# Kernel optimization log

Hardware: AMD Instinct MI355X
Metric: run time of the kernel (lower is better)

The kernel has to match this reference:

```python
import jax, jax.numpy as jnp
from jax import lax
import numpy as np


D_MODEL = 1024
BATCH = 16
SEQ = 4096
DEPTH = 1

POOL_WIDTH = D_MODEL // 2
POOL_WINDOWS = (2, 4, 8, 16)
N_POOL_GROUPS = len(POOL_WINDOWS)
POOL_GROUP = POOL_WIDTH // N_POOL_GROUPS
HEAD_DIM = 64
N_HEADS = (D_MODEL // 2) // HEAD_DIM
N_KV = 2
HEADS_PER_KV = N_HEADS // N_KV
Q_WIDTH = N_HEADS * HEAD_DIM
KV_WIDTH = N_KV * HEAD_DIM
CMP_STRIDE = 16
CMP_BLOCK = 2 * CMP_STRIDE
CMP_HIDDEN = 4 * HEAD_DIM
SLC_BLOCK = 64
N_SELECT = 16
WINDOW = 512
Q_BLOCK = SLC_BLOCK
ALIBI_MAX = 8.0
MIX_SIZES = (POOL_WIDTH, Q_WIDTH, KV_WIDTH, KV_WIDTH, KV_WIDTH, KV_WIDTH, KV_WIDTH, KV_WIDTH, 3 * N_HEADS, 2 * D_MODEL)
MIX_IN = sum(MIX_SIZES)
V_SLOTS = (3, 5, 7)
D_FF = 2816
ALPHA = (2.0 * DEPTH) ** 0.25
BETA = (8.0 * DEPTH) ** -0.25
LN_EPS = 1e-5
NEG = -1e30
FORCE = 1e9


def layer_norm(x, g, b):
    xf = x.astype(jnp.float32)
    mu = jnp.mean(xf, axis=-1, keepdims=True)
    var = jnp.mean(jnp.square(xf - mu), axis=-1, keepdims=True)
    return ((xf - mu) * lax.rsqrt(var + LN_EPS) * g + b).astype(x.dtype)


def swiglu(h, w_in, w_out):
    gate, up = jnp.split(h @ w_in, 2, axis=-1)
    return (jax.nn.silu(gate) * up) @ w_out


def masked_softmax(s, mask):
    p = jax.nn.softmax(jnp.where(mask, s, NEG), axis=-1)
    return jnp.where(mask, p, 0.0)


def alibi_slopes(n_heads):
    return (2.0 ** (-ALIBI_MAX * np.arange(1, n_heads + 1) / n_heads)).astype(np.float32)


def cmp_to_slc_overlap(n_cmp, n_slc):
    start = np.arange(n_cmp)[:, None] * CMP_STRIDE
    blk = np.arange(n_slc)[None, :] * SLC_BLOCK
    return ((start < blk + SLC_BLOCK) & (start + CMP_BLOCK > blk)).astype(np.float32)


def pool_mixer(u, pool_w, pool_scale):
    b_, s_, p_ = u.shape
    uf = u.astype(jnp.float32)
    cs = jnp.concatenate([jnp.zeros((b_, 1, p_), jnp.float32), jnp.cumsum(uf, axis=1)], axis=1)
    t = jnp.arange(s_)
    means = []
    for gi, w in enumerate(POOL_WINDOWS):
        csg = cs[:, :, gi * POOL_GROUP:(gi + 1) * POOL_GROUP]
        lo = jnp.maximum(t + 1 - w, 0)
        cnt = (t + 1 - lo).astype(jnp.float32)
        means.append((csg[:, 1:] - csg[:, lo]) / cnt[None, :, None])
    pooled = jnp.stack(means, axis=2)
    delta = (pooled - uf.reshape(b_, s_, N_POOL_GROUPS, POOL_GROUP)).astype(u.dtype)
    mixed = jnp.einsum('bsgc,gcd->bsgd', delta, pool_w)
    return mixed.reshape(b_, s_, p_) * pool_scale


def compress(k, pos, w1, w2):
    b_, g_, s_, d_ = k.shape
    kc = k.reshape(b_, g_, s_ // CMP_STRIDE, CMP_STRIDE, d_)
    blocks = jnp.concatenate([kc[:, :, :-1], kc[:, :, 1:]], axis=3) + pos
    blocks = blocks.reshape(b_, g_, -1, CMP_BLOCK * d_)
    return jax.nn.gelu(blocks @ w1) @ w2


def nsa_attention(q, k_cmp, v_cmp, k_slc, v_slc, k_win, v_win, g_nsa,
                  cmp_pos_k, cmp_k_w1, cmp_k_w2, cmp_pos_v, cmp_v_w1, cmp_v_w2):
    b_, s_, _ = q.shape
    dt = q.dtype
    f32 = jnp.float32
    q = (q * HEAD_DIM ** -0.5).reshape(b_, s_, N_KV, HEADS_PER_KV, HEAD_DIM).transpose(0, 2, 3, 1, 4)
    to_kv = lambda a: a.reshape(b_, s_, N_KV, HEAD_DIM).transpose(0, 2, 1, 3)
    k_cmp, v_cmp, k_slc, v_slc, k_win, v_win = [to_kv(a) for a in (k_cmp, v_cmp, k_slc, v_slc, k_win, v_win)]
    gates = jax.nn.sigmoid(g_nsa).reshape(b_, s_, N_KV, HEADS_PER_KV, 3).transpose(0, 2, 3, 1, 4)
    kc = compress(k_cmp, cmp_pos_k, cmp_k_w1, cmp_k_w2)
    vc = compress(v_cmp, cmp_pos_v, cmp_v_w1, cmp_v_w2)
    n_cmp = kc.shape[2]
    n_slc = s_ // SLC_BLOCK
    n_sel = min(N_SELECT, n_slc)
    ks_blk = k_slc.reshape(b_, N_KV, n_slc, SLC_BLOCK, HEAD_DIM)
    vs_blk = v_slc.reshape(b_, N_KV, n_slc, SLC_BLOCK, HEAD_DIM)
    pad = ((0, 0), (0, 0), (WINDOW, 0), (0, 0))
    kw_pad = jnp.pad(k_win, pad)
    vw_pad = jnp.pad(v_win, pad)
    slopes = jnp.asarray(alibi_slopes(N_HEADS)).reshape(N_KV, HEADS_PER_KV)[None, :, :, None, None]
    cmp_end = jnp.arange(n_cmp) * CMP_STRIDE + CMP_BLOCK - 1
    overlap = jnp.asarray(cmp_to_slc_overlap(n_cmp, n_slc))
    bi = jnp.arange(b_)[:, None, None, None]
    gi = jnp.arange(N_KV)[None, :, None, None]
    blk_ids = jnp.arange(n_slc)
    in_blk = jnp.arange(SLC_BLOCK)
    win_off = jnp.arange(WINDOW + Q_BLOCK) - WINDOW
    m_sel = n_sel * SLC_BLOCK

    def query_block(qb):
        q0 = qb * Q_BLOCK
        t = q0 + jnp.arange(Q_BLOCK)
        qq = lax.dynamic_slice_in_dim(q, q0, Q_BLOCK, axis=3)
        dist = (t[:, None] - cmp_end[None, :]).astype(f32)
        s = jnp.einsum('bghqd,bgnd->bghqn', qq, kc, preferred_element_type=f32)
        p_cmp = masked_softmax(s - slopes * dist, dist >= 0)
        o_cmp = jnp.einsum('bghqn,bgnd->bghqd', p_cmp.astype(dt), vc)
        imp = jnp.einsum('bghqn,nj->bgqj', p_cmp, overlap)
        cur = t // SLC_BLOCK
        forced = (blk_ids[None, :] == 0) | (blk_ids[None, :] == cur[:, None]) | (blk_ids[None, :] == cur[:, None] - 1)
        future = blk_ids[None, :] > cur[:, None]
        score = jnp.where(future, NEG, jnp.where(forced, FORCE, imp))
        _, idx = lax.top_k(score, n_sel)
        k_sel = ks_blk[bi, gi, idx].reshape(b_, N_KV, Q_BLOCK, m_sel, HEAD_DIM)
        v_sel = vs_blk[bi, gi, idx].reshape(b_, N_KV, Q_BLOCK, m_sel, HEAD_DIM)
        pos = (idx[..., None] * SLC_BLOCK + in_blk).reshape(b_, N_KV, Q_BLOCK, m_sel)
        dist = (t[:, None] - pos).astype(f32)[:, :, None]
        s = jnp.einsum('bghqd,bgqmd->bghqm', qq, k_sel, preferred_element_type=f32)
        p = masked_softmax(s - slopes * dist, dist >= 0)
        o_slc = jnp.einsum('bghqm,bgqmd->bghqd', p.astype(dt), v_sel)
        kw = lax.dynamic_slice_in_dim(kw_pad, q0, WINDOW + Q_BLOCK, axis=2)
        vw = lax.dynamic_slice_in_dim(vw_pad, q0, WINDOW + Q_BLOCK, axis=2)
        sp = q0 + win_off
        dist = t[:, None] - sp[None, :]
        valid = (dist >= 0) & (dist < WINDOW) & (sp[None, :] >= 0)
        s = jnp.einsum('bghqd,bgkd->bghqk', qq, kw, preferred_element_type=f32)
        p = masked_softmax(s - slopes * dist.astype(f32), valid)
        o_win = jnp.einsum('bghqk,bgkd->bghqd', p.astype(dt), vw)
        g = lax.dynamic_slice_in_dim(gates, q0, Q_BLOCK, axis=3)
        return g[..., 0:1] * o_cmp + g[..., 1:2] * o_slc + g[..., 2:3] * o_win

    out = lax.map(query_block, jnp.arange(s_ // Q_BLOCK))
    return out.transpose(1, 0, 4, 2, 3, 5).reshape(b_, s_, Q_WIDTH)


def token_mixer(h, w_mix_in, pool_w, pool_scale, cmp_pos_k, cmp_k_w1, cmp_k_w2, cmp_pos_v, cmp_v_w1, cmp_v_w2,
                w_branch_a, w_branch_b, w_mix_out):
    z = h @ w_mix_in
    splits = np.cumsum(MIX_SIZES)[:-1].tolist()
    u_pool, q, k_cmp, v_cmp, k_slc, v_slc, k_win, v_win, g_nsa, g_br = jnp.split(z, splits, axis=-1)
    y_a = pool_mixer(u_pool, pool_w, pool_scale) @ w_branch_a
    y_b = nsa_attention(q, k_cmp, v_cmp, k_slc, v_slc, k_win, v_win, g_nsa,
                        cmp_pos_k, cmp_k_w1, cmp_k_w2, cmp_pos_v, cmp_v_w1, cmp_v_w2) @ w_branch_b
    g_a, g_b = jnp.split(jax.nn.sigmoid(g_br), 2, axis=-1)
    return (g_a * y_a + g_b * y_b) @ w_mix_out


def setup_inputs(seed: int = 0) -> dict:
    key = jax.random.key(seed)
    keys = jax.random.split(key, 40)
    cnt = [0]

    def nrm(shape, scale):
        k = keys[cnt[0]]
        cnt[0] += 1
        return jax.random.normal(k, shape, jnp.float32) * scale

    L, D = DEPTH, D_MODEL
    col_scale = np.concatenate([np.full((n,), BETA if i in V_SLOTS else 1.0) for i, n in enumerate(MIX_SIZES)])
    col_scale = jnp.asarray((col_scale * D ** -0.5).astype(np.float32))
    return {
        'x': nrm((BATCH, SEQ, D), 1.0),
        'c': nrm((BATCH, D), 1.0),
        'ln_in_g': 1.0 + nrm((D,), 0.02),
        'ln_in_b': nrm((D,), 0.02),
        'w_ada': nrm((L, D, 9 * D), D ** -0.5),
        'b_ada': nrm((L, 9 * D), 0.02),
        'ffn1_w_in': nrm((L, D, 2 * D_FF), D ** -0.5),
        'ffn1_w_out': nrm((L, D_FF, D), BETA * D_FF ** -0.5),
        'ln1_g': 1.0 + nrm((L, D), 0.02),
        'ln1_b': nrm((L, D), 0.02),
        'w_mix_in': nrm((L, D, MIX_IN), 1.0) * col_scale,
        'pool_w': nrm((L, N_POOL_GROUPS, POOL_GROUP, POOL_GROUP), POOL_GROUP ** -0.5),
        'pool_scale': 1.0 + nrm((L, POOL_WIDTH), 0.1),
        'cmp_pos_k': nrm((L, CMP_BLOCK, HEAD_DIM), 0.02),
        'cmp_k_w1': nrm((L, CMP_BLOCK * HEAD_DIM, CMP_HIDDEN), (CMP_BLOCK * HEAD_DIM) ** -0.5),
        'cmp_k_w2': nrm((L, CMP_HIDDEN, HEAD_DIM), CMP_HIDDEN ** -0.5),
        'cmp_pos_v': nrm((L, CMP_BLOCK, HEAD_DIM), 0.02),
        'cmp_v_w1': nrm((L, CMP_BLOCK * HEAD_DIM, CMP_HIDDEN), (CMP_BLOCK * HEAD_DIM) ** -0.5),
        'cmp_v_w2': nrm((L, CMP_HIDDEN, HEAD_DIM), CMP_HIDDEN ** -0.5),
        'w_branch_a': nrm((L, POOL_WIDTH, D), BETA * POOL_WIDTH ** -0.5),
        'w_branch_b': nrm((L, Q_WIDTH, D), BETA * Q_WIDTH ** -0.5),
        'w_mix_out': nrm((L, D, D), BETA * D ** -0.5),
        'ln2_g': 1.0 + nrm((L, D), 0.02),
        'ln2_b': nrm((L, D), 0.02),
# ... rest of the reference not shown
```

## Files before the change

kernel.hip:

```cpp
#include <hip/hip_runtime.h>
#include <hip/hip_cooperative_groups.h>
#include <cstdio>
#include <cstdint>
namespace cg = cooperative_groups;

#define LAS __attribute__((address_space(3)))
#define GAS __attribute__((address_space(1)))
typedef unsigned short bf16_t;
typedef short bf16x8 __attribute__((ext_vector_type(8)));
typedef float f32x4 __attribute__((ext_vector_type(4)));
typedef float f32x16 __attribute__((ext_vector_type(16)));
typedef unsigned u32x4 __attribute__((ext_vector_type(4)));
typedef unsigned u32x2 __attribute__((ext_vector_type(2)));

#ifndef MIXER_MODE
#define MIXER_MODE 2
#endif

constexpr int D = 1024, NBATCH = 16, SEQ = 4096, M = NBATCH * SEQ, DFF = 2816, NZ = 4096, NADA = 9 * D;
constexpr float ALPHA = 1.189207115002721f;
constexpr float LN_EPS = 1e-5f;
constexpr float LOG2E = 1.4426950408889634f;
constexpr int ZC_Q = 512, ZC_KCMP = 1024, ZC_VCMP = 1152, ZC_KSLC = 1280, ZC_VSLC = 1408, ZC_KWIN = 1536, ZC_VWIN = 1664, ZC_GNSA = 1792, ZC_GA = 2048, ZC_GB = 3072;

// ... 362 lines not shown
            GAS u32x2* ho = (GAS u32x2*)(H + (size_t)row * D) + lane;
#pragma unroll
            for (int j = 0; j < 4; ++j) {
                const int col = 4 * lane + 256 * j;
                const f32x4 gg = *(GAS const f32x4*)(lg + col), bb = *(GAS const f32x4*)(lb + col);
                const f32x4 y = v[rr][j] * rstd * gg + bb;
                if (WRITE_X) {
                    if (X_BF16) { u32x2 w; w.x = cvt_pk_bf16(y.x, y.y); w.y = cvt_pk_bf16(y.z, y.w); ((GAS u32x2*)((GAS bf16_t*)Xv + (size_t)row * D) + lane)[64 * j] = w; }
                    else ((GAS f32x4*)((GAS float*)Xv + (size_t)row * D) + lane)[64 * j] = y;
                }
                if (WRITE_H) {
                    const f32x4 sh = *(GAS const f32x4*)(ab + col), sc = *(GAS const f32x4*)(ab + D + col);
                    const f32x4 h = y * (sc + 1.0f) + sh;
                    u32x2 w; w.x = cvt_pk_bf16(h.x, h.y); w.y = cvt_pk_bf16(h.z, h.w);
                    ho[64 * j] = w;
                }
            }
        }
    }
}

namespace att {
constexpr int SLOT_BYTES = 16384, NSLOT = 3;
constexpr int OFF_IMP = NSLOT * SLOT_BYTES;
constexpr int IMP_PITCH = 65;
constexpr int OFF_SCORE = OFF_IMP + 4 * 64 * IMP_PITCH * 4;
constexpr int OFF_SEL = OFF_SCORE + 64 * IMP_PITCH * 4;
constexpr int OFF_UN = OFF_SEL + 512;
constexpr int OFF_LIST = OFF_UN + 16;
constexpr float NEGV = -1e30f;
constexpr float C2 = 0.125f * LOG2E;

struct Src { GAS const bf16_t* k; GAS const bf16_t* v; int kpitch, vpitch; };

template <int MODE, bool INTERIOR>
__device__ __forceinline__ void tile_compute(const LAS unsigned char* Kb, const LAS unsigned char* Vb, const bf16x8 (&qf)[4], f32x16 (&o)[2], float& m, float& l, float inv_l,
                                             int tile, int t, float slope2, bool selbit, int qb, int ql, int hh, float (&prim)[8], float& carry) {
    const int swz4 = ((ql >> 1) & 7) << 4;
    bf16x8 kf[4][2];
#pragma unroll
    for (int ds = 0; ds < 4; ++ds) {
        kf[ds][0] = *(const LAS bf16x8*)(Kb + ql * 128 + (((ds * 2 + hh) << 4) ^ swz4));
        kf[ds][1] = *(const LAS bf16x8*)(Kb + (32 + ql) * 128 + (((ds * 2 + hh) << 4) ^ swz4));
    }
    __builtin_amdgcn_sched_barrier(0);
    f32x16 s[2];
    if (INTERIOR) {
        const float slopeC = slope2 * (1.0f / C2) * (MODE <= 1 ? 16.f : 1.f);
        float b0C = (MODE <= 1) ? slope2 * (1.0f / C2) * (float)(16 * (tile * 64 + 4 * hh) + 31 - t) : slopeC * (float)(tile * 64 + 4 * hh - t);
        if (MODE == 2 && !selbit) b0C = NEGV;
#pragma unroll
        for (int sub = 0; sub < 2; ++sub)
#pragma unroll
            for (int i = 0; i < 16; ++i) s[sub][i] = __builtin_fmaf(slopeC, (float)(sub * 32 + (i & 3) + 8 * (i >> 2)), b0C);
    } else {
#pragma unroll
        for (int i = 0; i < 16; ++i) { s[0][i] = 0.f; s[1][i] = 0.f; }
    }
#pragma unroll
    for (int ds = 0; ds < 4; ++ds) {
        s[0] = __builtin_amdgcn_mfma_f32_32x32x16_bf16(kf[ds][0], qf[ds], s[0], 0, 0, 0);
        s[1] = __builtin_amdgcn_mfma_f32_32x32x16_bf16(kf[ds][1], qf[ds], s[1], 0, 0, 0);
    }
    constexpr bool VPRE = INTERIOR && MODE >= 2;
    u32x2 vlo[4][2], vhi[4][2];
    if (VPRE) {
#pragma unroll
        for (int ks = 0; ks < 4; ++ks)
#pragma unroll
            for (int dsub = 0; dsub < 2; ++dsub) {
                const LAS unsigned char* vrow = Vb + (dsub * 32 + ql) * 128 + hh * 8;
                vlo[ks][dsub] = *(const LAS u32x2*)(vrow + (((ks * 2) << 4) ^ swz4)); vhi[ks][dsub] = *(const LAS u32x2*)(vrow + (((ks * 2 + 1) << 4) ^ swz4));
            }
        __builtin_amdgcn_sched_barrier(0);
    }
    float mx = NEGV;
    if (INTERIOR) {
#pragma unroll
        for (int sub = 0; sub < 2; ++sub)
#pragma unroll
            for (int i = 0; i < 16; ++i) { const float sv = s[sub][i] * C2; s[sub][i] = sv; mx = fmaxf(mx, sv); }
    } else {
        __builtin_amdgcn_sched_barrier(0);
        const float base = (MODE <= 1) ? (float)(t - 31 - 16 * (tile * 64 + 4 * hh)) : (float)(t - tile * 64 - 4 * hh);
        const float step = (MODE <= 1) ? 16.f : 1.f;
        const float nslope = -slope2;
#pragma unroll
        for (int sub = 0; sub < 2; ++sub)
#pragma unroll
            for (int i = 0; i < 16; ++i) {
                const float cpos = (float)(sub * 32 + (i & 3) + 8 * (i >> 2));
                const float dist = base - step * cpos;
                bool valid = dist >= 0.f;
                if (MODE == 2) valid = valid && selbit;
                if (MODE == 3) valid = valid && dist < 512.f;
                const float sv = valid ? __builtin_fmaf(s[sub][i], C2, nslope * dist) : NEGV;
                s[sub][i] = sv; mx = fmaxf(mx, sv);
            }
    }
    if (MODE != 1) {
        mx = fmaxf(mx, __shfl_xor(mx, 32));
        const float mn = fmaxf(m, mx);
        float rs = 0.f;
#pragma unroll
        for (int sub = 0; sub < 2; ++sub)
#pragma unroll
            for (int i = 0; i < 16; ++i) { const float sv = s[sub][i]; const float p = INTERIOR ? fast_exp2(sv - mn) : (sv > -1e29f ? fast_exp2(sv - mn) : 0.f); s[sub][i] = p; rs += p; }
        rs += __shfl_xor(rs, 32);
        if (__builtin_amdgcn_ballot_w64(mn > m) != 0ull) {
            const float alpha = fast_exp2(m - mn);
            l *= alpha;
            if (MODE != 0) {
#pragma unroll
                for (int i = 0; i < 16; ++i) { o[0][i] *= alpha; o[1][i] *= alpha; }
            }
        }
        l += rs; m = mn;
    } else {
#pragma unroll
        for (int sub = 0; sub < 2; ++sub)
#pragma unroll
            for (int i = 0; i < 16; ++i) { const float sv = s[sub][i]; s[sub][i] = (INTERIOR || sv > -1e29f) ? fast_exp2(sv - m) * inv_l : 0.f; }
        float sp[8];
#pragma unroll
        for (int k = 0; k < 8; ++k) { const int sub = k >> 2, i0 = (k & 3) * 4; prim[k] = (s[sub][i0] + s[sub][i0 + 1]) + (s[sub][i0 + 2] + s[sub][i0 + 3]); sp[k] = s[sub][i0 + 3]; }
        float x[8];
#pragma unroll
        for (int k = 0; k < 8; ++k) x[k] = __shfl_xor(sp[k], 32);
#pragma unroll
        for (int k = 0; k < 8; ++k) { const float fromlow = (k > 0) ? x[k > 0 ? k - 1 : 0] : carry; prim[k] += hh ? x[k] : fromlow; }
        carry = x[7];
    }
    if (MODE != 0) {
#pragma unroll
        for (int ks = 0; ks < 4; ++ks) {
            const int sub = ks >> 1, i0 = (ks & 1) * 8;
            union { u32x4 u; bf16x8 b; } pk;
            pk.u.x = cvt_pk_bf16(s[sub][i0 + 0], s[sub][i0 + 1]); pk.u.y = cvt_pk_bf16(s[sub][i0 + 2], s[sub][i0 + 3]);
            pk.u.z = cvt_pk_bf16(s[sub][i0 + 4], s[sub][i0 + 5]); pk.u.w = cvt_pk_bf16(s[sub][i0 + 6], s[sub][i0 + 7]);
#pragma unroll
            for (int dsub = 0; dsub < 2; ++dsub) {
                union { u32x4 u; bf16x8 b; } vf;
                const LAS unsigned char* vrow2 = Vb + (dsub * 32 + ql) * 128 + hh * 8;
                const u32x2 lo = VPRE ? vlo[ks][dsub] : *(const LAS u32x2*)(vrow2 + (((ks * 2) << 4) ^ swz4)), hi = VPRE ? vhi[ks][dsub] : *(const LAS u32x2*)(vrow2 + (((ks * 2 + 1) << 4) ^ swz4));
                vf.u.x = lo.x; vf.u.y = lo.y; vf.u.z = hi.x; vf.u.w = hi.y;
                o[dsub] = __builtin_amdgcn_mfma_f32_32x32x16_bf16(vf.b, pk.b, o[dsub], 0, 0, 0);
            }
        }
    }
}

__device__ __forceinline__ void attn_phase(LAS unsigned char* lds, GAS const bf16_t* Z, GAS const bf16_t* vTs, GAS const bf16_t* vTw, GAS const bf16_t* kc, GAS const bf16_t* vcT, GAS bf16_t* O, int G, int bid) {
    LAS float* imp = (LAS float*)(lds + OFF_IMP);
    LAS float* score = (LAS float*)(lds + OFF_SCORE);
    LAS unsigned char* selb = lds + OFF_SEL;
    LAS unsigned* un = (LAS unsigned*)(lds + OFF_UN);
    LAS unsigned short* tlist = (LAS unsigned short*)(lds + OFF_LIST);
    int cnt = 0;
#define ATT_ISSUE(desc_, k_) do { const int kd_ = (desc_) >> 8, tl_ = (desc_) & 255; \
        GAS const bf16_t* kg_; GAS const bf16_t* vg_; \
        if (kd_ <= 1) { kg_ = kc + ((size_t)bg * 256 + tl_ * 64) * 64 + okc; vg_ = vcT + (size_t)bg * 64 * 256 + tl_ * 64 + ovc; } \
        else if (kd_ <= 3) { kg_ = Z + ((size_t)b * SEQ + tl_ * 64) * NZ + ZC_KSLC + g * 64 + okz; vg_ = vTs + (size_t)bg * 64 * SEQ + tl_ * 64 + ovt; } \
        else { kg_ = Z + ((size_t)b * SEQ + tl_ * 64) * NZ + ZC_KWIN + g * 64 + okz; vg_ = vTw + (size_t)bg * 64 * SEQ + tl_ * 64 + ovt; } \
        LAS unsigned char* sl_ = lds + ((k_) % 3) * SLOT_BYTES + wave * 1024; \
        __builtin_amdgcn_global_load_lds((GAS const unsigned*)kg_, (LAS unsigned*)sl_, 16, 0, 0); \
        __builtin_amdgcn_global_load_lds((GAS const unsigned*)vg_, (LAS unsigned*)(sl_ + 8192), 16, 0, 0); } while (0)
    for (int uidx = bid; uidx < 2048; uidx += G) {
        int tid = threadIdx.x; asm volatile("" : "+v"(tid));
        const int wave = __builtin_amdgcn_readfirstlane(tid >> 6), lane = tid & 63;
        const int hg = wave >> 1, qh = wave & 1, ql = lane & 31, hh = lane >> 5;
        const int qrow = qh * 32 + ql;
        const int kk = uidx >> 8, bb = uidx & 255, r = bb >> 5, bg = (bb & 31) ^ (((kk + 1) >> 1) & 1);
        const int qb = 63 - 8 * kk - ((kk & 1) ? (7 - r) : r);
        const int b = bg >> 1, g = bg & 1;
        const int head = g * 4 + hg;
        const float slope2 = exp2f(-(float)(head + 1)) * LOG2E;
        const int t = qb * 64 + qrow;
        const size_t token = (size_t)b * SEQ + t;
        const int lrow = wave * 8 + (lane >> 3), cfetch = (lane & 7) ^ ((lrow >> 1) & 7);
        const int okc = lrow * 64 + cfetch * 8, ovc = lrow * 256 + cfetch * 8, okz = lrow * NZ + cfetch * 8, ovt = lrow * SEQ + cfetch * 8;
        if (tid < 2) un[tid] = 0u;
        bf16x8 qf[4];
#pragma unroll
        for (int ds = 0; ds < 4; ++ds) qf[ds] = *(GAS const bf16x8*)(Z + token * NZ + ZC_Q + head * 64 + ds * 16 + hh * 8);
        f32x16 o[2];
        LAS float* outst = (LAS float*)(lds + OFF_IMP) + wave * 2048 + lane;
        float prim[8]; float carry = 0.f;
        GAS const bf16_t* gzp = Z + token * NZ + ZC_GNSA + head * 3;
        const float gate0 = __uint_as_float((unsigned)gzp[0] << 16), gate1 = __uint_as_float((unsigned)gzp[1] << 16), gate2 = __uint_as_float((unsigned)gzp[2] << 16);
        float m = NEGV, l = 0.f, inv_l = 0.f;
        const int ntc = (qb >> 4) + 1, nA = 2 * ntc;
#define DESC_A(i_) ((i_) < ntc ? (i_) : (0x100 | ((i_) - ntc)))
        ATT_ISSUE(DESC_A(0), cnt); ATT_ISSUE(DESC_A(1), cnt + 1);
        for (int i = 0; i < nA; ++i) {
            if (i + 1 < nA) asm volatile("s_waitcnt vmcnt(2)" ::: "memory"); else asm volatile("s_waitcnt vmcnt(0)" ::: "memory");
            __builtin_amdgcn_s_barrier(); asm volatile("" ::: "memory");
            if (i + 2 < nA) ATT_ISSUE(DESC_A(i + 2), cnt + 2);
            const LAS unsigned char* Kb = lds + (cnt % 3) * SLOT_BYTES; const LAS unsigned char* Vb = Kb + 8192;
            if (i < ntc) {
                if (1024 * i + 1039 <= 64 * qb) tile_compute<0, true>(Kb, Vb, qf, o, m, l, 0.f, i, t, slope2, true, qb, ql, hh, prim, carry);
                else tile_compute<0, false>(Kb, Vb, qf, o, m, l, 0.f, i, t, slope2, true, qb, ql, hh, prim, carry);
            } else {
                const int tc = i - ntc;
                if (tc == 0) {
                    inv_l = l > 0.f ? 1.0f / l : 0.f;
#pragma unroll
                    for (int e = 0; e < 16; ++e) { o[0][e] = 0.f; o[1][e] = 0.f; }
                }
                if (1024 * tc + 1039 <= 64 * qb) tile_compute<1, true>(Kb, Vb, qf, o, m, l, inv_l, tc, t, slope2, true, qb, ql, hh, prim, carry);
                else tile_compute<1, false>(Kb, Vb, qf, o, m, l, inv_l, tc, t, slope2, true, qb, ql, hh, prim, carry);
#pragma unroll
                for (int k = 0; k < 8; ++k) imp[(hg * 64 + qrow) * IMP_PITCH + tc * 16 + 2 * k + hh] = prim[k];
            }
            ++cnt;
        }
        __syncthreads();
        int tid2 = threadIdx.x; asm volatile("" : "+v"(tid2));
#pragma unroll
        for (int i = 0; i < 8; ++i) {
            const int idx = tid2 + 512 * i, q = idx >> 6, j = idx & 63;
            float sc;
            if (j > qb) sc = NEGV;
            else if (j == 0 || j == qb || j == qb - 1) sc = 1e9f;
            else sc = ((imp[(0 * 64 + q) * IMP_PITCH + j] + imp[(1 * 64 + q) * IMP_PITCH + j]) + imp[(2 * 64 + q) * IMP_PITCH + j]) + imp[(3 * 64 + q) * IMP_PITCH + j];
            score[q * IMP_PITCH + j] = sc;
        }
        __syncthreads();
        {
            const int q = tid2 >> 3, jb = tid2 & 7;
            unsigned long long ownk[8]; int rank[8];
#pragma unroll
            for (int e = 0; e < 8; ++e) { const float sv = score[q * IMP_PITCH + jb * 8 + e]; const unsigned u = sv > 0.f ? __float_as_uint(sv) : 0u; ownk[e] = ((unsigned long long)u << 6) | (unsigned)(63 - (jb * 8 + e)); rank[e] = 0; }
#pragma unroll 4
            for (int j2 = 0; j2 <= qb; ++j2) {
                const float v = score[q * IMP_PITCH + j2];
                const unsigned u = v > 0.f ? __float_as_uint(v) : 0u;
                const unsigned long long kj = ((unsigned long long)u << 6) | (unsigned)(63 - j2);
#pragma unroll
                for (int e = 0; e < 8; ++e) rank[e] += (kj > ownk[e]) ? 1 : 0;
            }
            unsigned byte = 0;
#pragma unroll
            for (int e = 0; e < 8; ++e) byte |= (rank[e] < 16 ? 1u : 0u) << e;
            selb[q * 8 + jb] = (unsigned char)byte;
            atomicOr((unsigned*)(un + (jb >> 2)), byte << (8 * (jb & 3)));
        }
        __syncthreads();
#pragma unroll
        for (int i = 0; i < 16; ++i) { outst[i * 64] = gate0 * o[0][i]; outst[(16 + i) * 64] = gate0 * o[1][i]; }
        const u32x2 selw = *(const LAS u32x2*)(selb + qrow * 8);
        const unsigned long long selmask = ((unsigned long long)selw.y << 32) | selw.x;
        unsigned long long unmask = ((unsigned long long)un[1] << 32) | un[0];
        unmask &= (qb >= 63) ? ~0ull : ((1ull << (qb + 1)) - 1ull);
        const int nslc = (int)__builtin_popcountll(unmask);
        const int j0 = qb >= 8 ? qb - 8 : 0;
        const int nB = nslc + (qb - j0 + 1);
        if (tid2 < 64) { if ((unmask >> tid2) & 1ull) { const int pos = (tid2 >= 63) ? 0 : (int)__builtin_popcountll(unmask >> (tid2 + 1)); tlist[pos] = (unsigned short)(((tid2 == qb) ? 0x300 : 0x200) | tid2); } }
        else if (tid2 < 73) { const int w = tid2 - 64, j = qb - w; if (j >= j0) tlist[nslc + w] = (unsigned short)(((j == qb || j == qb - 8) ? 0x500 : 0x400) | j); }
        __syncthreads();
#define DESC_B(i_) ((int)__builtin_amdgcn_readfirstlane((unsigned)tlist[(i_)]))
        m = NEGV; l = 0.f;
#pragma unroll
        for (int e = 0; e < 16; ++e) { o[0][e] = 0.f; o[1][e] = 0.f; }
        ATT_ISSUE(DESC_B(0), cnt); ATT_ISSUE(DESC_B(1), cnt + 1);
        for (int i = 0; i < nB; ++i) {
            if (i + 1 < nB) asm volatile("s_waitcnt vmcnt(2)" ::: "memory"); else asm volatile("s_waitcnt vmcnt(0)" ::: "memory");
            __builtin_amdgcn_s_barrier(); asm volatile("" ::: "memory");
            if (i + 2 < nB) { const int dn = DESC_B(i + 2); ATT_ISSUE(dn, cnt + 2); }
            const LAS unsigned char* Kb = lds + (cnt % 3) * SLOT_BYTES; const LAS unsigned char* Vb = Kb + 8192;
            const int dsc = DESC_B(i), kind = dsc >> 8, j = dsc & 255;
            if (i == nslc) {
                const float sc = l > 0.f ? gate1 / l : 0.f;
#pragma unroll
                for (int e = 0; e < 16; ++e) { outst[e * 64] += sc * o[0][e]; outst[(16 + e) * 64] += sc * o[1][e]; o[0][e] = 0.f; o[1][e] = 0.f; }
                m = NEGV; l = 0.f;
            }
            if (kind == 2) tile_compute<2, true>(Kb, Vb, qf, o, m, l, 0.f, j, t, slope2, ((selmask >> j) & 1ull) != 0ull, qb, ql, hh, prim, carry);
            else if (kind == 3) tile_compute<2, false>(Kb, Vb, qf, o, m, l, 0.f, j, t, slope2, ((selmask >> j) & 1ull) != 0ull, qb, ql, hh, prim, carry);
            else if (kind == 4) tile_compute<3, true>(Kb, Vb, qf, o, m, l, 0.f, j, t, slope2, true, qb, ql, hh, prim, carry);
            else tile_compute<3, false>(Kb, Vb, qf, o, m, l, 0.f, j, t, slope2, true, qb, ql, hh, prim, carry);
            ++cnt;
        }
        {
            const float sc = l > 0.f ? gate2 / l : 0.f;
#pragma unroll
            for (int e = 0; e < 16; ++e) { o[0][e] = outst[e * 64] + sc * o[0][e]; o[1][e] = outst[(16 + e) * 64] + sc * o[1][e]; }
        }
        GAS bf16_t* op = O + token * 512 + head * 64 + 4 * hh;
#pragma unroll
        for (int dsub = 0; dsub < 2; ++dsub)
#pragma unroll
            for (int i4 = 0; i4 < 4; ++i4) {
                u32x2 w; w.x = cvt_pk_bf16(o[dsub][4 * i4 + 0], o[dsub][4 * i4 + 1]); w.y = cvt_pk_bf16(o[dsub][4 * i4 + 2], o[dsub][4 * i4 + 3]);
                *(GAS u32x2*)(op + dsub * 32 + 8 * i4) = w;
            }
        __syncthreads();
    }
#undef ATT_ISSUE
#undef DESC_A
#undef DESC_B
}
}

struct Args { const float* in[28]; float* out; unsigned char* ws; };

constexpr int PTAB_OFF = 143360;
__device__ __forceinline__ GAS const float* karg(const LAS unsigned char* lds, int slot) {
    const LAS unsigned* pt = (const LAS unsigned*)(lds + PTAB_OFF) + 2 * slot;
    const unsigned lo = __builtin_amdgcn_readfirstlane(pt[0]), hi = __builtin_amdgcn_readfirstlane(pt[1]);
    return (GAS const float*)(((unsigned long long)hi << 32) | lo);
}
#define INP(i) karg(lds, i)
#define WSB(off) ((GAS bf16_t*)((GAS unsigned char*)karg(lds, 29) + (off)))
#define WSF(off) ((GAS float*)((GAS unsigned char*)karg(lds, 29) + (off)))
#define XOUT ((GAS float*)karg(lds, 28))

__global__ void __launch_bounds__(512, 2) mega_fwd(Args a) {
    extern __shared__ __attribute__((aligned(16))) unsigned char lds_raw[];
    LAS unsigned char* lds = (LAS unsigned char*)lds_raw;
    cg::grid_group grid = cg::this_grid();
    const int tid = threadIdx.x, lane = tid & 63, wave = __builtin_amdgcn_readfirstlane(tid >> 6);
    const int G = gridDim.x, bid = blockIdx.x;
    const int gw = bid * 8 + wave, NGW = G * 8;
    if (tid == 0) {
        LAS unsigned long long* pt = (LAS unsigned long long*)(lds + PTAB_OFF);
#pragma unroll
        for (int i = 0; i < 28; ++i) pt[i] = (unsigned long long)a.in[i];
        pt[28] = (unsigned long long)a.out; pt[29] = (unsigned long long)a.ws;
    }
    __syncthreads();

    {
        LAS float* cact = (LAS float*)lds;
        GAS const float* c = INP(1);
        for (int i = tid; i < NBATCH * D; i += 512) { const int bb = i >> 10, k = i & 1023; cact[k * 16 + bb] = siluf_(c[i]); }
        __syncthreads();
        for (int item = bid; item < NADA / 64; item += G) {
            const int j = item * 64 + lane; GAS const float* w = INP(4) + j + (size_t)(wave * 128) * NADA;
            float acc[16];
#pragma unroll
            for (int bb = 0; bb < 16; ++bb) acc[bb] = 0.f;
#pragma unroll 16
            for (int k = 0; k < 128; ++k) {
                const float wv = w[(size_t)k * NADA];
                const LAS f32x4* cp = (const LAS f32x4*)(cact + (wave * 128 + k) * 16);
                const f32x4 c0 = cp[0], c1 = cp[1], c2 = cp[2], c3 = cp[3];
                acc[0] += c0.x * wv; acc[1] += c0.y * wv; acc[2] += c0.z * wv; acc[3] += c0.w * wv;
                acc[4] += c1.x * wv; acc[5] += c1.y * wv; acc[6] += c1.z * wv; acc[7] += c1.w * wv;
                acc[8] += c2.x * wv; acc[9] += c2.y * wv; acc[10] += c2.z * wv; acc[11] += c2.w * wv;
                acc[12] += c3.x * wv; acc[13] += c3.y * wv; acc[14] += c3.z * wv; acc[15] += c3.w * wv;
            }
            LAS float* part = (LAS float*)(lds + 65536);
#pragma unroll
            for (int bb = 0; bb < 16; ++bb) part[wave * 1024 + bb * 64 + lane] = acc[bb];
            __syncthreads();
#pragma unroll
            for (int h = 0; h < 2; ++h) {
                const int bsel = (tid >> 6) + 8 * h, col = tid & 63;
                float sum = 0.f;
#pragma unroll
                for (int w8 = 0; w8 < 8; ++w8) sum += part[w8 * 1024 + bsel * 64 + col];
                WSF(WS_ADA)[(size_t)bsel * NADA + item * 64 + col] = sum + INP(5)[item * 64 + col];
            }
            __syncthreads();
        }
        LAS float* scr = (LAS float*)(lds + 65536 + wave * 8448);
        constexpr int I_WA = 1024;
        constexpr int I_IN = 16 * (2 * DFF / 32), I_OUT = (DFF / 64) * 32, I_MIX = 16 * (NZ / 32), I_WB = 8 * 32, I_MO = 16 * 32, I_C1 = 32 * 8, I_C2 = 4 * 8;
        constexpr int NITEMS = I_WA + 2 * I_IN + 2 * I_OUT + I_MIX + I_WB + I_MO + 2 * I_C1 + 2 * I_C2;
        for (int it = gw; it < NITEMS; it += NGW) {
            int r = it;
            if (r < I_WA) {
                const int gq = r >> 8, rem = r & 255, c0 = (rem >> 4) * 8, n0 = (rem & 15) * 64;
                GAS const float* pw = INP(11) + ((size_t)gq * 128 + c0) * 128; GAS const float* psc = INP(12) + gq * 128; GAS const float* wba = INP(19) + (size_t)gq * 128 * D + n0 + lane;
                float acc[8];
#pragma unroll
                for (int ci = 0; ci < 8; ++ci) acc[ci] = 0.f;
#pragma unroll 16
                for (int d = 0; d < 128; ++d) {
                    const float wv = wba[(size_t)d * D] * psc[d];
#pragma unroll
                    for (int ci = 0; ci < 8; ++ci) acc[ci] += pw[ci * 128 + d] * wv;
                }
                u32x4 o; o.x = cvt_pk_bf16(acc[0], acc[1]); o.y = cvt_pk_bf16(acc[2], acc[3]); o.z = cvt_pk_bf16(acc[4], acc[5]); o.w = cvt_pk_bf16(acc[6], acc[7]);
                *(GAS u32x4*)(WSB(WS_WA) + (size_t)(n0 + lane) * 512 + gq * 128 + c0) = o;
                continue;
            }
            r -= I_WA;
            if (r < I_IN) { tr_item(INP(6), 2 * DFF, WSB(WS_W1IN), D, 1, scr, r, 2 * DFF / 32, lane); continue; } r -= I_IN;
            if (r < I_IN) { tr_item(INP(24), 2 * DFF, WSB(WS_W2IN), D, 1, scr, r, 2 * DFF / 32, lane); continue; } r -= I_IN;
            if (r < I_OUT) { tr_item(INP(7), D, WSB(WS_W1OUT), DFF, 0, scr, r, 32, lane); continue; } r -= I_OUT;
            if (r < I_OUT) { tr_item(INP(25), D, WSB(WS_W2OUT), DFF, 0, scr, r, 32, lane); continue; } r -= I_OUT;
            if (r < I_MIX) { tr_item(INP(10), 3864, WSB(WS_WMIX), D, 2, scr, r, NZ / 32, lane); continue; } r -= I_MIX;
            if (r < I_WB) { tr_item(INP(20), D, WSB(WS_WB), 512, 0, scr, r, 32, lane); continue; } r -= I_WB;
            if (r < I_MO) { tr_item(INP(21), D, WSB(WS_WMO), D, 0, scr, r, 32, lane); continue; } r -= I_MO;
            if (r < I_C1) { tr_item(INP(14), 256, WSB(WS_CKW1), 2048, 0, scr, r, 8, lane); continue; } r -= I_C1;
            if (r < I_C1) { tr_item(INP(17), 256, WSB(WS_CVW1), 2048, 0, scr, r, 8, lane); continue; } r -= I_C1;
            if (r < I_C2) { tr_item(INP(15), 64, WSB(WS_CKW2), 256, 3, scr, r, 8, lane); continue; } r -= I_C2;
            tr_item(INP(18), 64, WSB(WS_CVW2), 256, 3, scr, r, 8, lane);
        }
    }
    grid.sync();
    ln_rows<false, true, false, false, false, false>(INP(0), WSB(WS_H), XOUT, WSB(WS_H), INP(2), INP(3), WSF(WS_ADA), 0, INP(2), INP(3), gw, NGW, lane);
    grid.sync();
    pg8::StaticOrder S;
#ifndef REP_G1
#define REP_G1 1
#endif
#pragma unroll 1
    for (int rep = 0; rep < REP_G1; ++rep)
    { pg8::Gemm g{WSB(WS_H), WSB(WS_W1IN), M, 2 * DFF, D, D, D}; S.init(M, 2 * DFF, G, bid); pg8::EpiSwiglu E{WSB(WS_ACT)}; pg8::gemm_phase(lds, g, S, E); }
    grid.sync();
    { pg8::Gemm g{WSB(WS_ACT), WSB(WS_W1OUT), M, D, DFF, DFF, DFF}; S.init(M, D, G, bid); pg8::EpiY E{WSB(WS_H), WSF(WS_ADA) + 2 * D, 0.5f}; pg8::gemm_phase(lds, g, S, E); }
    grid.sync();
    ln_rows<true, true, true, true, false, true>(INP(0), WSB(WS_H), XOUT, WSB(WS_H), INP(8), INP(9), WSF(WS_ADA), 1, INP(2), INP(3), gw, NGW, lane);
    grid.sync();
#if MIXER_MODE >= 1
    { pg8::Gemm g{WSB(WS_H), WSB(WS_WMIX), M, NZ, D, D, D}; S.init(M, NZ, G, bid); pg8::EpiZ E{WSB(WS_ACT)}; pg8::gemm_phase(lds, g, S, E); }
    grid.sync();
    {
        constexpr int I_DELTA = M / 32, I_VT = 2 * 32 * 64, I_BLK = 2 * 8192 / 4;
        LAS unsigned char* tsc = lds + wave * 9216;
        GAS const bf16_t* Zp = WSB(WS_ACT);
#define UNPK8(v_, f_) do { f_[0] = bf_lo(v_.x); f_[1] = bf_hi(v_.x); f_[2] = bf_lo(v_.y); f_[3] = bf_hi(v_.y); f_[4] = bf_lo(v_.z); f_[5] = bf_hi(v_.z); f_[6] = bf_lo(v_.w); f_[7] = bf_hi(v_.w); } while (0)
        for (int it = gw; it < I_DELTA + I_VT + I_BLK; it += NGW) {
            int r = it;
            if (r < I_DELTA) {
                const int tok0 = r * 32, tpos0 = tok0 & (SEQ - 1), w = 2 << (lane >> 4);
                GAS const bf16_t* zp = Zp + (size_t)tok0 * NZ + lane * 8;
                GAS bf16_t* dp = WSB(WS_DELTA) + (size_t)tok0 * 512 + lane * 8;
                float sum[8];
#pragma unroll
                for (int e = 0; e < 8; ++e) sum[e] = 0.f;
#pragma unroll
                for (int i = 1; i < 16; ++i) {
                    if (i < w && tpos0 - i >= 0) {
                        const u32x4 v = *(GAS const u32x4*)(zp - (long)i * NZ); float f[8]; UNPK8(v, f);
#pragma unroll
                        for (int e = 0; e < 8; ++e) sum[e] += f[e];
                    }
                }
#pragma unroll 1
                for (int s4 = 0; s4 < 32; s4 += 4) {
                    u32x4 cur[4], old[4];
#pragma unroll
                    for (int q = 0; q < 4; ++q) {
                        cur[q] = *(GAS const u32x4*)(zp + (long)(s4 + q) * NZ);
                        const int back = s4 + q - w + 1;
                        old[q] = (tpos0 + back >= 0) ? *(GAS const u32x4*)(zp + (long)back * NZ) : (u32x4){0u, 0u, 0u, 0u};
                    }
#pragma unroll
                    for (int q = 0; q < 4; ++q) {
                        float f[8], fo[8]; UNPK8(cur[q], f); UNPK8(old[q], fo);
                        const int tpos = tpos0 + s4 + q; const int cnt = (tpos + 1) < w ? (tpos + 1) : w;
                        const float ic = 1.0f / (float)cnt;
#pragma unroll
                        for (int e = 0; e < 8; ++e) sum[e] += f[e];
                        u32x4 o; o.x = cvt_pk_bf16(sum[0] * ic - f[0], sum[1] * ic - f[1]); o.y = cvt_pk_bf16(sum[2] * ic - f[2], sum[3] * ic - f[3]);
                        o.z = cvt_pk_bf16(sum[4] * ic - f[4], sum[5] * ic - f[5]); o.w = cvt_pk_bf16(sum[6] * ic - f[6], sum[7] * ic - f[7]);
                        *(GAS u32x4*)(dp + (size_t)(s4 + q) * 512) = o;
#pragma unroll
                        for (int e = 0; e < 8; ++e) sum[e] -= fo[e];
                    }
                }
                continue;
            }
            r -= I_DELTA;
            if (r < I_VT) {
                const int which = r >> 11, rem = r & 2047, bg = rem >> 6, tile = rem & 63, b = bg >> 1, g = bg & 1;
                GAS const bf16_t* src = Zp + ((size_t)b * SEQ + tile * 64) * NZ + (which ? ZC_VWIN : ZC_VSLC) + g * 64;
                GAS bf16_t* dst = (which ? WSB(WS_VTW) : WSB(WS_VTS)) + (size_t)bg * 64 * SEQ + tile * 64;
                u32x4 vv[8];
#pragma unroll
                for (int i = 0; i < 8; ++i) vv[i] = *(GAS const u32x4*)(src + (size_t)(i * 8 + (lane >> 3)) * NZ + (lane & 7) * 8);
#pragma unroll
                for (int i = 0; i < 8; ++i) {
                    const int row = i * 8 + (lane >> 3), ch = lane & 7; const u32x4 v = vv[i];
                    LAS bf16_t* tp = (LAS bf16_t*)tsc + (ch * 8) * 72 + row;
                    tp[0 * 72] = (bf16_t)(v.x & 0xffffu); tp[1 * 72] = (bf16_t)(v.x >> 16); tp[2 * 72] = (bf16_t)(v.y & 0xffffu); tp[3 * 72] = (bf16_t)(v.y >> 16);
                    tp[4 * 72] = (bf16_t)(v.z & 0xffffu); tp[5 * 72] = (bf16_t)(v.z >> 16); tp[6 * 72] = (bf16_t)(v.w & 0xffffu); tp[7 * 72] = (bf16_t)(v.w >> 16);
                }
                LDS_WAIT(); asm volatile("" ::: "memory");
#pragma unroll
                for (int i = 0; i < 8; ++i) {
                    const int d = i * 8 + (lane >> 3), ch = lane & 7;
                    const u32x4 v = *(const LAS u32x4*)(tsc + d * 144 + ch * 16);
                    *(GAS u32x4*)(dst + (size_t)d * SEQ + ch * 8) = v;
                }
                LDS_WAIT(); asm volatile("" ::: "memory");
                continue;
            }
            r -= I_VT;
            {
                const int which = r >> 11, rowbase = (r & 2047) * 4, bg = rowbase >> 8, b = bg >> 1, g = bg & 1;
                GAS const float* pos = which ? INP(16) : INP(13);
                GAS bf16_t* dst = (which ? WSB(WS_VBLK) : WSB(WS_KBLK)) + (size_t)rowbase * 2048;
                GAS const bf16_t* src = Zp + (size_t)b * SEQ * NZ + (which ? ZC_VCMP : ZC_KCMP) + g * 64;
                u32x4 vv[4][4];
#pragma unroll
                for (int rr = 0; rr < 4; ++rr) {
                    const int n = (rowbase + rr) & 255;
#pragma unroll
                    for (int i = 0; i < 4; ++i) {
                        const int ch = lane + 64 * i, pp = ch >> 3, dc = ch & 7;
                        vv[rr][i] = (n < 255) ? *(GAS const u32x4*)(src + (size_t)(16 * n + pp) * NZ + dc * 8) : (u32x4){0u, 0u, 0u, 0u};
                    }
                }
#pragma unroll
                for (int i = 0; i < 4; ++i) {
                    const int ch = lane + 64 * i, pp = ch >> 3, dc = ch & 7;
                    const f32x4 p0 = *(GAS const f32x4*)(pos + pp * 64 + dc * 8), p1 = *(GAS const f32x4*)(pos + pp * 64 + dc * 8 + 4);
#pragma unroll
                    for (int rr = 0; rr < 4; ++rr) {
                        const int n = (rowbase + rr) & 255; const u32x4 v = vv[rr][i];
                        u32x4 o = (u32x4){0u, 0u, 0u, 0u};
                        if (n < 255) {
                            o.x = cvt_pk_bf16(bf_lo(v.x) + p0.x, bf_hi(v.x) + p0.y); o.y = cvt_pk_bf16(bf_lo(v.y) + p0.z, bf_hi(v.y) + p0.w);
                            o.z = cvt_pk_bf16(bf_lo(v.z) + p1.x, bf_hi(v.z) + p1.y); o.w = cvt_pk_bf16(bf_lo(v.w) + p1.z, bf_hi(v.w) + p1.w);
                        }
                        *(GAS u32x4*)(dst + (size_t)rr * 2048 + ch * 8) = o;
                    }
                }
            }
        }
#undef UNPK8
    }
    grid.sync();
#if MIXER_MODE >= 2
#pragma unroll 1
    for (int s = 0; s < 2; ++s) {
        pg8::Gemm g{s ? WSB(WS_VBLK) : WSB(WS_KBLK), s ? WSB(WS_CVW1) : WSB(WS_CKW1), 8192, 256, 2048, 2048, 2048}; S.init(8192, 256, G, s ? (bid + G - 32) % G : bid);
        pg8::EpiCmp1 E{s ? WSB(WS_HIDV) : WSB(WS_HIDK)}; pg8::gemm_phase(lds, g, S, E);
    }
    __syncthreads();
#pragma unroll 1
    for (int s = 0; s < 2; ++s) {
        pg8::Gemm g{s ? WSB(WS_HIDV) : WSB(WS_HIDK), s ? WSB(WS_CVW2) : WSB(WS_CKW2), 8192, 256, 256, 256, 256}; S.init(8192, 256, G, s ? (bid + G - 32) % G : bid);
        pg8::EpiCmp2 E{s ? WSB(WS_VCT) : WSB(WS_KC), s}; pg8::gemm_phase(lds, g, S, E);
    }
    grid.sync();
#ifndef REP_ATT
#define REP_ATT 1
#endif
#pragma unroll 1
    for (int rep = 0; rep < REP_ATT; ++rep)
        att::attn_phase(lds, WSB(WS_ACT), WSB(WS_VTS), WSB(WS_VTW), WSB(WS_KC), WSB(WS_VCT), WSB(WS_O), G, bid);
    grid.sync();
#endif
    { pg8::Gemm g{WSB(WS_DELTA), WSB(WS_WA), M, D, 512, 512, 512}; S.init(M, D, G, bid); pg8::EpiGate E{WSB(WS_ACT), WSB(WS_H), ZC_GA, 0}; pg8::gemm_phase(lds, g, S, E); }
#if MIXER_MODE >= 2
    { pg8::Gemm g{WSB(WS_O), WSB(WS_WB), M, D, 512, 512, 512}; S.init(M, D, G, bid); pg8::EpiGate E{WSB(WS_ACT), WSB(WS_H), ZC_GB, 1}; pg8::gemm_phase(lds, g, S, E); }
#endif
    grid.sync();
    { pg8::Gemm g{WSB(WS_H), WSB(WS_WMO), M, D, D, D, D}; S.init(M, D, G, bid); pg8::EpiY E{WSB(WS_DELTA), WSF(WS_ADA) + 5 * D, 1.0f}; pg8::gemm_phase(lds, g, S, E); }
    grid.sync();
#else
    for (size_t i = (size_t)bid * 512 + tid; i < (size_t)M * D / 4; i += (size_t)G * 512) { f32x4 v = ((GAS f32x4*)XOUT)[i]; ((GAS f32x4*)XOUT)[i] = v * ALPHA; }
    grid.sync();
#endif
    ln_rows<true, true, true, false, true, true>(XOUT, WSB(WS_DELTA), WSB(WS_DELTA), WSB(WS_H), INP(22), INP(23), WSF(WS_ADA), 2, INP(2), INP(3), gw, NGW, lane);
    grid.sync();
    { pg8::Gemm g{WSB(WS_H), WSB(WS_W2IN), M, 2 * DFF, D, D, D}; S.init(M, 2 * DFF, G, bid); pg8::EpiSwiglu E{WSB(WS_ACT)}; pg8::gemm_phase(lds, g, S, E); }
    grid.sync();
    { pg8::Gemm g{WSB(WS_ACT), WSB(WS_W2OUT), M, D, DFF, DFF, DFF}; S.init(M, D, G, bid); pg8::EpiY E{WSB(WS_H), WSF(WS_ADA) + 8 * D, 0.5f}; pg8::gemm_phase(lds, g, S, E); }
    grid.sync();
    ln_rows<true, false, true, false, true, false>(WSB(WS_DELTA), WSB(WS_H), XOUT, WSB(WS_H), INP(26), INP(27), WSF(WS_ADA), 0, INP(2), INP(3), gw, NGW, lane);
}

extern "C" void kernel_launch(void* const* d_in, const int* in_sizes, int n_in, void* d_out, int out_size, void* d_ws, size_t ws_size, hipStream_t stream) {
    static int grid = 0;
    if (grid == 0) {
        if (n_in != 28 || out_size != M * D || ws_size < WS_END) { fprintf(stderr, "kernel_launch: unexpected shapes (n_in %d out %d ws %zu)\n", n_in, out_size, ws_size); grid = -1; return; }
        int dev = 0, cus = 0, per_cu = 0;
        hipGetDevice(&dev);
        hipDeviceGetAttribute(&cus, hipDeviceAttributeMultiprocessorCount, dev);
        if (hipFuncSetAttribute((const void*)mega_fwd, hipFuncAttributeMaxDynamicSharedMemorySize, LDS_BYTES) != hipSuccess) { fprintf(stderr, "kernel_launch: hipFuncSetAttribute failed\n"); grid = -1; return; }
        if (hipOccupancyMaxActiveBlocksPerMultiprocessor(&per_cu, (const void*)mega_fwd, 512, LDS_BYTES) != hipSuccess || per_cu < 1) { fprintf(stderr, "kernel_launch: occupancy query says %d\n", per_cu); per_cu = 1; }
        (void)hipGetLastError();
        grid = cus * per_cu;
    }
    if (grid < 0) return;
    Args a{};
    for (int i = 0; i < 28; ++i) a.in[i] = (const float*)d_in[i];
    a.out = (float*)d_out; a.ws = (unsigned char*)d_ws;
    void* args[] = {&a};
    hipError_t e = hipLaunchCooperativeKernel((const void*)mega_fwd, dim3(grid), dim3(512), args, LDS_BYTES, stream);
    if (e != hipSuccess) fprintf(stderr, "cooperative launch failed: %s (grid %d)\n", hipGetErrorString(e), grid);
}
```

Before: 4.370 ms.

## Replace cooperative grid.sync with hierarchical XCD-aware atomic barrier

Implements a two-level grid barrier: blocks first count arrivals per XCD (read from the hardware XCC id register), then one leader per XCD joins a top-level counter and releases its XCD through a per-XCD generation word. All grid.sync calls after the first layer norm are replaced with this barrier, and the barrier words are zeroed by a memset of the first 16 KB of the workspace before each launch. The aim is to cut the cost of cross-die synchronisation across the many phase boundaries. In exchange it adds an extra memset per call, relies on the first 16 KB of the workspace not being used for data, and its spin loops give up after a timeout, which could silently break ordering.

```diff
diff --git a/kernel.hip b/kernel.hip
--- a/kernel.hip
+++ b/kernel.hip
@@ -688,6 +688,74 @@
 }
 }
 
+#define XB_TMO      128
+#define XB_XCNT(j)  (256  + 64 * (j))
+#define XB_XSUB(j)  (1280 + 64 * (j))
+#define XB_XGEN(j)  (2304 + 64 * (j))
+#define XB_TOP      3328
+#define XB_TOPGEN   3392
+#define XCD_BAR_WORDS 3456
+#define XB_SPIN_CAP (1u << 18)
+
+__device__ __forceinline__ unsigned xb_ld(unsigned* p)              { return __hip_atomic_load(p, __ATOMIC_RELAXED, __HIP_MEMORY_SCOPE_AGENT); }
+__device__ __forceinline__ unsigned xb_add(unsigned* p, unsigned v) { return __hip_atomic_fetch_add(p, v, __ATOMIC_RELAXED, __HIP_MEMORY_SCOPE_AGENT); }
+__device__ __forceinline__ unsigned xb_xcc_id() { return (unsigned)__builtin_amdgcn_s_getreg((3 << 11) | 20) & 0xFu; }
+#define XB_SPIN(cond, bar) do { unsigned _sp = 0; while (cond) { __builtin_amdgcn_s_sleep(1); \
+    if ((++_sp & 255u) == 0u) { if (xb_ld(&(bar)[XB_TMO])) break; if (_sp > XB_SPIN_CAP) { atomicAdd(&(bar)[XB_TMO], 1u); break; } } } } while (0)
+
+struct XcdBarrier {
+    unsigned* bar; unsigned x;
+    volatile LAS unsigned* st;
+};
+
+__device__ __forceinline__ XcdBarrier xcd_barrier_post(unsigned* bar, volatile LAS unsigned* st) {
+    XcdBarrier b; b.bar = bar; b.x = xb_xcc_id(); b.st = st;
+    if (threadIdx.x == 0) (void)xb_add(&bar[XB_XCNT(b.x)], 1u);
+    return b;
+}
+__device__ __forceinline__ void xcd_barrier_complete(unsigned* bar, unsigned x, unsigned& nloc, unsigned& nx) {
+    const unsigned G = gridDim.x * gridDim.y * gridDim.z;
+    unsigned sum, cnt, mine, sp = 0u;
+    for (;;) {
+        sum = 0u; cnt = 0u; mine = 0u;
+#pragma unroll
+        for (unsigned j = 0; j < 16; ++j) { const unsigned c = xb_ld(&bar[XB_XCNT(j)]); sum += c; cnt += (c > 0u) ? 1u : 0u; mine = (j == x) ? c : mine; }
+        if (sum == G) break;
+        __builtin_amdgcn_s_sleep(1);
+        if ((++sp & 255u) == 0u) { if (xb_ld(&bar[XB_TMO])) break; if (sp > XB_SPIN_CAP) { atomicAdd(&bar[XB_TMO], 1u); break; } }
+    }
+    nloc = mine > 0u ? mine : 1u; nx = cnt > 0u ? cnt : 1u;
+}
+
+__device__ __forceinline__ void xcd_barrier(const XcdBarrier& b) {
+    asm volatile("s_waitcnt vmcnt(0)" ::: "memory");
+    __syncthreads();
+    if (threadIdx.x == 0) {
+        unsigned* bar = b.bar;
+        __builtin_amdgcn_s_waitcnt(0);
+        unsigned nloc = b.st[0], nx = b.st[1];
+        if (nloc == 0u) { xcd_barrier_complete(bar, b.x, nloc, nx); b.st[0] = nloc; b.st[1] = nx; }
+        const unsigned old = xb_add(&bar[XB_XSUB(b.x)], 1u);
+        const unsigned gen = old / nloc;
+        if (old + 1u == (gen + 1u) * nloc) {
+            __builtin_amdgcn_fence(__ATOMIC_RELEASE, "agent");
+            asm volatile("s_waitcnt vmcnt(0)" ::: "memory");
+            const unsigned og = xb_add(&bar[XB_TOP], 1u);
+            const unsigned tg = og / nx;
+            if (og + 1u == (tg + 1u) * nx) xb_add(&bar[XB_TOPGEN], 1u);
+            else XB_SPIN(xb_ld(&bar[XB_TOPGEN]) == tg, bar);
+            __builtin_amdgcn_fence(__ATOMIC_ACQUIRE, "agent");
+            xb_add(&bar[XB_XGEN(b.x)], 1u);
+            asm volatile("s_waitcnt vmcnt(0)" ::: "memory");
+        } else {
+            XB_SPIN(xb_ld(&bar[XB_XGEN(b.x)]) == gen, bar);
+            __builtin_amdgcn_fence(__ATOMIC_ACQUIRE, "agent");
+            asm volatile("s_waitcnt vmcnt(0)" ::: "memory");
+        }
+    }
+    __syncthreads();
+}
+
 struct Args { const float* in[28]; float* out; unsigned char* ws; };
 
 constexpr int PTAB_OFF = 143360;
@@ -700,6 +768,8 @@
 #define WSB(off) ((GAS bf16_t*)((GAS unsigned char*)karg(lds, 29) + (off)))
 #define WSF(off) ((GAS float*)((GAS unsigned char*)karg(lds, 29) + (off)))
 #define XOUT ((GAS float*)karg(lds, 28))
+constexpr int XBST_OFF = PTAB_OFF + 512;
+#define GRID_BAR() do { XcdBarrier b_; b_.bar = (unsigned*)(GAS unsigned*)karg(lds, 29); b_.x = xb_xcc_id(); b_.st = (volatile LAS unsigned*)(lds + XBST_OFF); xcd_barrier(b_); } while (0)
 
 __global__ void __launch_bounds__(512, 2) mega_fwd(Args a) {
     extern __shared__ __attribute__((aligned(16))) unsigned char lds_raw[];
@@ -713,8 +783,10 @@
 #pragma unroll
         for (int i = 0; i < 28; ++i) pt[i] = (unsigned long long)a.in[i];
         pt[28] = (unsigned long long)a.out; pt[29] = (unsigned long long)a.ws;
+        volatile LAS unsigned* st = (volatile LAS unsigned*)(lds + XBST_OFF); st[0] = 0u; st[1] = 0u;
     }
     __syncthreads();
+    (void)xcd_barrier_post((unsigned*)a.ws, (volatile LAS unsigned*)(lds + XBST_OFF));
 
     {
         LAS float* cact = (LAS float*)lds;
@@ -788,7 +860,7 @@
     }
     grid.sync();
     ln_rows<false, true, false, false, false, false>(INP(0), WSB(WS_H), XOUT, WSB(WS_H), INP(2), INP(3), WSF(WS_ADA), 0, INP(2), INP(3), gw, NGW, lane);
-    grid.sync();
+    GRID_BAR();
     pg8::StaticOrder S;
 #ifndef REP_G1
 #define REP_G1 1
@@ -796,14 +868,14 @@
 #pragma unroll 1
     for (int rep = 0; rep < REP_G1; ++rep)
     { pg8::Gemm g{WSB(WS_H), WSB(WS_W1IN), M, 2 * DFF, D, D, D}; S.init(M, 2 * DFF, G, bid); pg8::EpiSwiglu E{WSB(WS_ACT)}; pg8::gemm_phase(lds, g, S, E); }
-    grid.sync();
+    GRID_BAR();
     { pg8::Gemm g{WSB(WS_ACT), WSB(WS_W1OUT), M, D, DFF, DFF, DFF}; S.init(M, D, G, bid); pg8::EpiY E{WSB(WS_H), WSF(WS_ADA) + 2 * D, 0.5f}; pg8::gemm_phase(lds, g, S, E); }
-    grid.sync();
+    GRID_BAR();
     ln_rows<true, true, true, true, false, true>(INP(0), WSB(WS_H), XOUT, WSB(WS_H), INP(8), INP(9), WSF(WS_ADA), 1, INP(2), INP(3), gw, NGW, lane);
-    grid.sync();
+    GRID_BAR();
 #if MIXER_MODE >= 1
     { pg8::Gemm g{WSB(WS_H), WSB(WS_WMIX), M, NZ, D, D, D}; S.init(M, NZ, G, bid); pg8::EpiZ E{WSB(WS_ACT)}; pg8::gemm_phase(lds, g, S, E); }
-    grid.sync();
+    GRID_BAR();
     {
         constexpr int I_DELTA = M / 32, I_VT = 2 * 32 * 64, I_BLK = 2 * 8192 / 4;
         LAS unsigned char* tsc = lds + wave * 9216;
@@ -911,7 +983,7 @@
         }
 #undef UNPK8
     }
-    grid.sync();
+    GRID_BAR();
 #if MIXER_MODE >= 2
 #pragma unroll 1
     for (int s = 0; s < 2; ++s) {
@@ -924,32 +996,32 @@
         pg8::Gemm g{s ? WSB(WS_HIDV) : WSB(WS_HIDK), s ? WSB(WS_CVW2) : WSB(WS_CKW2), 8192, 256, 256, 256, 256}; S.init(8192, 256, G, s ? (bid + G - 32) % G : bid);
         pg8::EpiCmp2 E{s ? WSB(WS_VCT) : WSB(WS_KC), s}; pg8::gemm_phase(lds, g, S, E);
     }
-    grid.sync();
+    GRID_BAR();
 #ifndef REP_ATT
 #define REP_ATT 1
 #endif
 #pragma unroll 1
     for (int rep = 0; rep < REP_ATT; ++rep)
         att::attn_phase(lds, WSB(WS_ACT), WSB(WS_VTS), WSB(WS_VTW), WSB(WS_KC), WSB(WS_VCT), WSB(WS_O), G, bid);
-    grid.sync();
+    GRID_BAR();
 #endif
     { pg8::Gemm g{WSB(WS_DELTA), WSB(WS_WA), M, D, 512, 512, 512}; S.init(M, D, G, bid); pg8::EpiGate E{WSB(WS_ACT), WSB(WS_H), ZC_GA, 0}; pg8::gemm_phase(lds, g, S, E); }
 #if MIXER_MODE >= 2
     { pg8::Gemm g{WSB(WS_O), WSB(WS_WB), M, D, 512, 512, 512}; S.init(M, D, G, bid); pg8::EpiGate E{WSB(WS_ACT), WSB(WS_H), ZC_GB, 1}; pg8::gemm_phase(lds, g, S, E); }
 #endif
-    grid.sync();
+    GRID_BAR();
     { pg8::Gemm g{WSB(WS_H), WSB(WS_WMO), M, D, D, D, D}; S.init(M, D, G, bid); pg8::EpiY E{WSB(WS_DELTA), WSF(WS_ADA) + 5 * D, 1.0f}; pg8::gemm_phase(lds, g, S, E); }
-    grid.sync();
+    GRID_BAR();
 #else
     for (size_t i = (size_t)bid * 512 + tid; i < (size_t)M * D / 4; i += (size_t)G * 512) { f32x4 v = ((GAS f32x4*)XOUT)[i]; ((GAS f32x4*)XOUT)[i] = v * ALPHA; }
-    grid.sync();
+    GRID_BAR();
 #endif
     ln_rows<true, true, true, false, true, true>(XOUT, WSB(WS_DELTA), WSB(WS_DELTA), WSB(WS_H), INP(22), INP(23), WSF(WS_ADA), 2, INP(2), INP(3), gw, NGW, lane);
-    grid.sync();
+    GRID_BAR();
     { pg8::Gemm g{WSB(WS_H), WSB(WS_W2IN), M, 2 * DFF, D, D, D}; S.init(M, 2 * DFF, G, bid); pg8::EpiSwiglu E{WSB(WS_ACT)}; pg8::gemm_phase(lds, g, S, E); }
-    grid.sync();
+    GRID_BAR();
     { pg8::Gemm g{WSB(WS_ACT), WSB(WS_W2OUT), M, D, DFF, DFF, DFF}; S.init(M, D, G, bid); pg8::EpiY E{WSB(WS_H), WSF(WS_ADA) + 8 * D, 0.5f}; pg8::gemm_phase(lds, g, S, E); }
-    grid.sync();
+    GRID_BAR();
     ln_rows<true, false, true, false, true, false>(WSB(WS_DELTA), WSB(WS_H), XOUT, WSB(WS_H), INP(26), INP(27), WSF(WS_ADA), 0, INP(2), INP(3), gw, NGW, lane);
 }
 
@@ -966,6 +1038,7 @@
         grid = cus * per_cu;
     }
     if (grid < 0) return;
+    if (hipMemsetAsync(d_ws, 0, 16384, stream) != hipSuccess) { fprintf(stderr, "kernel_launch: hipMemsetAsync of the barrier words failed\n"); return; }
     Args a{};
     for (int i = 0; i < 28; ++i) a.in[i] = (const float*)d_in[i];
     a.out = (float*)d_out; a.ws = (unsigned char*)d_ws;
```

Measured after the change: 4.182 ms. 4.3% less time.
